# Kernel optimization log

Measured on AMD Instinct MI355X. Metric: run time of the kernel, lower is better.

The kernel has to match this reference:

```python
"""One inference step (prompt group + sample group) of a hybrid decoder layer stack.

Per layer (post-norm with DeepNorm residual scaling, alpha=(2*DEPTH)^(1/4)):
  x <- LN1(alpha*x + 0.5*SwiGLU_1(x))                      (macaron half-step FFN)
  z  = x @ w_in -> [C | B | h | p | g_a | g_p]            (one combined input projection)
  y_a = B * conv3_causal(C * h)                           (short gated conv branch, width D_CONV)
  y_p = scale * blockdiag_linear(mean_trailing_w(p) - p)  (multi-scale pooling branch, windows 2/4/8/16)
  m   = sigmoid(g_a) * y_a + sigmoid(g_p) * y_p            (per-channel gated merge, D_MODEL wide)
  x <- LN2(alpha*x + m @ w_out)
  x <- LN3(alpha*x + 0.5*SwiGLU_2(x))                      (macaron half-step FFN)

Inputs:
  x_prompt   (BATCH, SEQ, D_MODEL)        positions 0..SEQ-1
  x_sample   (DEC_BATCH, DEC_SEQ, D_MODEL) positions PAST_LEN..PAST_LEN+DEC_SEQ-1
  state_conv (DEPTH, DEC_BATCH, CONV_WIDTH-1, D_CONV)  last 2 conv-input rows (C*h)
  state_pool (DEPTH, DEC_BATCH, POOL_STATE, D_POOL)    last 15 pooling-input rows (p)
  weights with a leading DEPTH axis.
Returns the tuple
  (y_prompt        (BATCH, SEQ, D_MODEL),
   y_sample        (DEC_BATCH, DEC_SEQ, D_MODEL),
   conv_prompt     (DEPTH, BATCH, CONV_WIDTH-1, D_CONV),
   pool_prompt     (DEPTH, BATCH, POOL_STATE, D_POOL),
   conv_sample     (DEPTH, DEC_BATCH, CONV_WIDTH-1, D_CONV),
   pool_sample     (DEPTH, DEC_BATCH, POOL_STATE, D_POOL))
"""
import jax, jax.numpy as jnp
from jax import lax

D_MODEL = 1024
BATCH = 8
SEQ = 2048
DEPTH = 1
DEC_BATCH = 128
DEC_SEQ = 1
PAST_LEN = 16384

D_CONV = D_MODEL
D_POOL = D_MODEL // 2
N_POOL_GROUPS = 4
POOL_GROUP = D_POOL // N_POOL_GROUPS
POOL_OUT_GROUP = D_MODEL // N_POOL_GROUPS
POOL_WINDOWS = (2, 4, 8, 16)
POOL_STATE = max(POOL_WINDOWS) - 1
CONV_WIDTH = 3
D_FF = ((8 * D_MODEL // 3 + 127) // 128) * 128
ALPHA = (2.0 * DEPTH) ** 0.25
BETA = (8.0 * DEPTH) ** -0.25
LN_EPS = 1e-5
SPLITS = [D_CONV, 2 * D_CONV, 3 * D_CONV, 3 * D_CONV + D_POOL, 3 * D_CONV + D_POOL + D_MODEL]
D_IN = 3 * D_CONV + D_POOL + 2 * D_MODEL


def layer_norm(x, g, b):
    xf = x.astype(jnp.float32)
    mu = jnp.mean(xf, axis=-1, keepdims=True)
    var = jnp.mean(jnp.square(xf - mu), axis=-1, keepdims=True)
    y = (xf - mu) * lax.rsqrt(var + LN_EPS)
    return (y * g.astype(jnp.float32) + b.astype(jnp.float32)).astype(x.dtype)


def swiglu(x, wg, wu, wd):
    hid = jax.nn.silu(jnp.einsum('btd,df->btf', x, wg)) * jnp.einsum('btd,df->btf', x, wu)
    return jnp.einsum('btf,fd->btd', hid, wd)


def short_conv(u_ext, conv_w, t_new):
    out = conv_w[0] * u_ext[:, 0:t_new]
    for k in range(1, CONV_WIDTH):
        out = out + conv_w[k] * u_ext[:, k:k + t_new]
    return out


def multiscale_pool(p_ext, pos0, t_new):
    pf = p_ext.astype(jnp.float32)
    bsz = pf.shape[0]
    cs = jnp.concatenate([jnp.zeros((bsz, 1, D_POOL), jnp.float32), jnp.cumsum(pf, axis=1)], axis=1)
    pos = pos0 + jnp.arange(t_new)
    outs = []
    for g, w in enumerate(POOL_WINDOWS):
        sl = slice(g * POOL_GROUP, (g + 1) * POOL_GROUP)
        hi = cs[:, POOL_STATE + 1:POOL_STATE + 1 + t_new, sl]
        lo = cs[:, POOL_STATE + 1 - w:POOL_STATE + 1 - w + t_new, sl]
        cnt = jnp.minimum(pos + 1, w).astype(jnp.float32)[None, :, None]
        outs.append((hi - lo) / cnt)
    mean = jnp.concatenate(outs, axis=-1)
    return (mean - pf[:, POOL_STATE:]).astype(p_ext.dtype)


def hybrid_layer(x, conv_state, pool_state, pos0, ln1_g, ln1_b, ffn1_wg, ffn1_wu, ffn1_wd,
                 w_in, conv_w, pool_w, pool_scale, w_out, ln2_g, ln2_b,
                 ffn2_wg, ffn2_wu, ffn2_wd, ln3_g, ln3_b):
    bsz, t_new, _ = x.shape
    x = layer_norm(ALPHA * x + 0.5 * swiglu(x, ffn1_wg, ffn1_wu, ffn1_wd), ln1_g, ln1_b)
    z = jnp.einsum('btd,de->bte', x, w_in)
    c_g, b_g, h, p, g_a, g_p = jnp.split(z, SPLITS, axis=-1)
    u = c_g * h
    u_ext = jnp.concatenate([conv_state.astype(u.dtype), u], axis=1)
    y_a = b_g * short_conv(u_ext, conv_w, t_new)
    p_ext = jnp.concatenate([pool_state.astype(p.dtype), p], axis=1)
    q = multiscale_pool(p_ext, pos0, t_new)
    y_p = jnp.einsum('btgc,gce->btge', q.reshape(bsz, t_new, N_POOL_GROUPS, POOL_GROUP), pool_w)
    y_p = y_p.reshape(bsz, t_new, D_MODEL) * pool_scale
    m = jax.nn.sigmoid(g_a) * y_a + jax.nn.sigmoid(g_p) * y_p
    x = layer_norm(ALPHA * x + jnp.einsum('btd,de->bte', m, w_out), ln2_g, ln2_b)
    x = layer_norm(ALPHA * x + 0.5 * swiglu(x, ffn2_wg, ffn2_wu, ffn2_wd), ln3_g, ln3_b)
    return x, u_ext[:, -(CONV_WIDTH - 1):], p_ext[:, -POOL_STATE:]


def setup_inputs(seed: int = 0) -> dict:
    key = jax.random.key(seed)
    ks = jax.random.split(key, 24)
    f32 = jnp.float32
    nrm = lambda k, shape, s: jax.random.normal(k, shape, f32) * s
    L = DEPTH
    return {
        "x_prompt": nrm(ks[0], (BATCH, SEQ, D_MODEL), 1.0),
        "x_sample": nrm(ks[1], (DEC_BATCH, DEC_SEQ, D_MODEL), 1.0),
        "state_conv": nrm(ks[2], (L, DEC_BATCH, CONV_WIDTH - 1, D_CONV), 1.0),
        "state_pool": nrm(ks[3], (L, DEC_BATCH, POOL_STATE, D_POOL), 1.0),
        "ln1_g": 1.0 + nrm(ks[4], (L, D_MODEL), 0.02),
        "ln1_b": nrm(ks[5], (L, D_MODEL), 0.02),
        "ffn1_wg": nrm(ks[6], (L, D_MODEL, D_FF), D_MODEL ** -0.5),
        "ffn1_wu": nrm(ks[7], (L, D_MODEL, D_FF), D_MODEL ** -0.5),
        "ffn1_wd": nrm(ks[8], (L, D_FF, D_MODEL), BETA * D_FF ** -0.5),
        "w_in": nrm(ks[9], (L, D_MODEL, D_IN), D_MODEL ** -0.5),
        "conv_w": nrm(ks[10], (L, CONV_WIDTH, D_CONV), CONV_WIDTH ** -0.5),
        "pool_w": nrm(ks[11], (L, N_POOL_GROUPS, POOL_GROUP, POOL_OUT_GROUP), POOL_GROUP ** -0.5),
        "pool_scale": 1.0 + nrm(ks[12], (L, D_MODEL), 0.02),
        "w_out": nrm(ks[13], (L, D_MODEL, D_MODEL), BETA * D_MODEL ** -0.5),
        "ln2_g": 1.0 + nrm(ks[14], (L, D_MODEL), 0.02),
        "ln2_b": nrm(ks[15], (L, D_MODEL), 0.02),
        "ffn2_wg": nrm(ks[16], (L, D_MODEL, D_FF), D_MODEL ** -0.5),
        "ffn2_wu": nrm(ks[17], (L, D_MODEL, D_FF), D_MODEL ** -0.5),
        "ffn2_wd": nrm(ks[18], (L, D_FF, D_MODEL), BETA * D_FF ** -0.5),
        "ln3_g": 1.0 + nrm(ks[19], (L, D_MODEL), 0.02),
        "ln3_b": nrm(ks[20], (L, D_MODEL), 0.02),
    }


def reference(x_prompt, x_sample, state_conv, state_pool, ln1_g, ln1_b, ffn1_wg, ffn1_wu, ffn1_wd,
              w_in, conv_w, pool_w, pool_scale, w_out, ln2_g, ln2_b,
              ffn2_wg, ffn2_wu, ffn2_wd, ln3_g, ln3_b):
    bp = x_prompt.shape[0]
    yp, ys = x_prompt, x_sample
    conv_p, pool_p, conv_s, pool_s = [], [], [], []
    for l in range(DEPTH):
        w = (ln1_g[l], ln1_b[l], ffn1_wg[l], ffn1_wu[l], ffn1_wd[l], w_in[l], conv_w[l], pool_w[l],
             pool_scale[l], w_out[l], ln2_g[l], ln2_b[l], ffn2_wg[l], ffn2_wu[l], ffn2_wd[l],
             ln3_g[l], ln3_b[l])
        zc = jnp.zeros((bp, CONV_WIDTH - 1, D_CONV), yp.dtype)
        zp = jnp.zeros((bp, POOL_STATE, D_POOL), yp.dtype)
        yp, cp, pp = hybrid_layer(yp, zc, zp, 0, *w)
        ys, cs_, ps_ = hybrid_layer(ys, state_conv[l], state_pool[l], PAST_LEN, *w)
        conv_p.append(cp); pool_p.append(pp); conv_s.append(cs_); pool_s.append(ps_)
    return (yp, ys, jnp.stack(conv_p), jnp.stack(pool_p), jnp.stack(conv_s), jnp.stack(pool_s))
```

## Files before the change

### kernel.hip

```cpp
#include <hip/hip_runtime.h>
#include <hip/hip_cooperative_groups.h>
#include <cstdio>
#include <cstdint>
namespace cg = cooperative_groups;

#define LAS __attribute__((address_space(3)))
typedef unsigned short bf16_t;
typedef short bf16x8 __attribute__((ext_vector_type(8)));
typedef float f32x4 __attribute__((ext_vector_type(4)));
typedef float f32x2 __attribute__((ext_vector_type(2)));
typedef unsigned u32x4 __attribute__((ext_vector_type(4)));
typedef unsigned u32x2 __attribute__((ext_vector_type(2)));

constexpr int D = 1024, FF = 2816, NGU = 2 * FF, NIN = 5632, DP = 512;
constexpr int SEQ = 2048, NB = 8, MPR = NB * SEQ, MS = 128, MT = MPR + MS, MPAD = 16640;
constexpr int ZLD = 3584;
constexpr float ALPHA = 1.18920711500272f;
constexpr float LN_EPS = 1e-5f;
constexpr size_t MiB = 1u << 20;
constexpr size_t WS_CTL = 0, WS_WGU1 = 1 * MiB, WS_WD1 = 12 * MiB, WS_WIN = 17 * MiB + 512 * 1024, WS_WOUT = 28 * MiB + 512 * 1024, WS_WGU2 = 30 * MiB + 512 * 1024,
                 WS_WD2 = 41 * MiB + 512 * 1024, WS_PW = 47 * MiB, WS_RA = 48 * MiB, WS_RC = 80 * MiB + 512 * 1024, WS_RB = 113 * MiB, WS_END = 227 * MiB;
static_assert(WS_RA + (size_t)MPAD * D * 2 <= WS_RC && WS_RC + (size_t)MPAD * D * 2 <= WS_RB && WS_RB + (size_t)MPAD * ZLD * 2 <= WS_END, "ws map");
constexpr size_t OUT_CONVP = (size_t)MT * D, OUT_POOLP = OUT_CONVP + (size_t)NB * 2 * D, OUT_CONVS = OUT_POOLP + (size_t)NB * 15 * DP, OUT_POOLS = OUT_CONVS + (size_t)MS * 2 * D,
                 OUT_END = OUT_POOLS + (size_t)MS * 15 * DP;
constexpr int LDS_BYTES = 147456;
constexpr int NPHASE = 11;

__device__ __forceinline__ unsigned cvt_pk_bf16(float lo, float hi) { unsigned r; asm volatile("v_cvt_pk_bf16_f32 %0, %1, %2" : "=v"(r) : "v"(lo), "v"(hi)); return r; }
__device__ __forceinline__ float bf_lo(unsigned w) { return __uint_as_float(w << 16); }
__device__ __forceinline__ float bf_hi(unsigned w) { return __uint_as_float(w & 0xffff0000u); }
__device__ __forceinline__ float sigmoidf_(float x) { return __builtin_amdgcn_rcpf(1.0f + __builtin_amdgcn_exp2f(x * -1.44269504088896f)); }
#define LDS_WAIT() asm volatile("s_waitcnt lgkmcnt(0)" ::: "memory")

namespace pg8 {
constexpr int BM = 256, BK = 64, HALF = 128, HTB = HALF * BK * 2, STAGE_BYTES = 8 * HTB, NXCD = 8, WGM = 8;
__host__ __device__ __forceinline__ int lds_byte(int r, int c) { const int st = (r >> 4) * 2 + (c >> 5), rr = r & 15, cc = c & 31, ob = rr * 64 + cc * 2; return st * 1024 + (ob ^ (((ob >> 9) & 1) << 5)); }
__host__ __device__ __forceinline__ void stage_rc(int b, int& R, int& C) { const int st = b / 1024, sb = b % 1024, swz = sb ^ (((sb >> 9) & 1) << 5); R = (st >> 1) * 16 + swz / 64; C = (st & 1) * 32 + (swz % 64) / 2; }
struct Unit { int pm, pn; };
struct Gemm { const bf16_t* A; const bf16_t* Bt; int M, N, K; };
struct StaticOrder {
    int nM, nN, nwg, G, c;
    __host__ __device__ void init(int M, int N, int G_, int c_) { nM = M / BM; nN = N / BM; nwg = nM * nN; G = G_; c = c_; }
    __host__ __device__ bool next(int i, Unit& u) const {
        const long L = (long)i * G + c; if (L >= nwg) return false;
        int wgid = (int)L; { const int q = nwg / NXCD, r = nwg % NXCD, xcd = wgid % NXCD, off = wgid / NXCD; wgid = (xcd < r ? xcd * (q + 1) : r * (q + 1) + (xcd - r) * q) + off; }
        const int nig = WGM * nN, gid = wgid / nig, fm = gid * WGM, gsz = (nM - fm) < WGM ? (nM - fm) : WGM;
        u.pm = fm + ((wgid % nig) % gsz); u.pn = (wgid % nig) / gsz; return true;
    }
};
template <class Epi, bool ALIGN_EPI, bool SP2>
__device__ __forceinline__ void gemm_phase(LAS unsigned char* lds, const Gemm g, const StaticOrder& S, const Epi& E) {
    const int tid = threadIdx.x, wid = __builtin_amdgcn_readfirstlane(tid >> 6), lane = tid & 63, wr = wid >> 2, wc = wid & 3, fr = lane & 15, fq = lane >> 4;
    const int K = g.K, nt = K / BK;
    unsigned voffA[2];
#pragma unroll
    for (int i = 0; i < 2; ++i) { int R, C; stage_rc(tid * 16 + i * 8192, R, C); voffA[i] = (unsigned)(R * K + C) * 2u; }
    const size_t kstep = (size_t)(BK * 2);
    const size_t hstep = (size_t)HALF * K * 2;
    const size_t tstep = 2 * hstep;
    const unsigned ldsw = (unsigned)wid * 1024u;
    const int aoff = lds_byte(wr * 64 + fr, fq * 8), boff = lds_byte(wc * 32 + fr, fq * 8);
#define PG8_SA(b, h) (((b) * 2 + (h)) * HTB)
#define PG8_SB(b, h) ((4 + (b) * 2 + (h)) * HTB)
#define PG8_STAGE(bufoff, gbase) do { _Pragma("unroll") for (int _i = 0; _i < 2; ++_i) \
        __builtin_amdgcn_global_load_lds((const unsigned*)((const char*)(gbase) + voffA[_i]), (LAS unsigned*)(lds + (bufoff) + ldsw + _i * 8192), 16, 0, 0); } while (0)
#define PG8_LDA(dst, b, h) do { _Pragma("unroll") for (int m = 0; m < 4; ++m) _Pragma("unroll") for (int k = 0; k < 2; ++k) dst[m][k] = *(const LAS bf16x8*)(lds + PG8_SA(b, h) + aoff + m * 2048 + k * 1024); } while (0)
#define PG8_LDB(dst, b, h) do { _Pragma("unroll") for (int n = 0; n < 2; ++n) _Pragma("unroll") for (int k = 0; k < 2; ++k) dst[n][k] = *(const LAS bf16x8*)(lds + PG8_SB(b, h) + boff + n * 2048 + k * 1024); } while (0)
#define PG8_MMA(ai, bj, At, Bt) do { __builtin_amdgcn_s_setprio(1); _Pragma("unroll") for (int m = 0; m < 4; ++m) _Pragma("unroll") for (int n = 0; n < 2; ++n) _Pragma("unroll") for (int k = 0; k < 2; ++k) \
        acc[ai][bj][m][n] = __builtin_amdgcn_mfma_f32_16x16x32_bf16(Bt[n][k], At[m][k], acc[ai][bj][m][n], 0, 0, 0); __builtin_amdgcn_s_setprio(0); } while (0)
#define PG8_WAIT_V(n) asm volatile("s_waitcnt vmcnt(" #n ")" ::: "memory")
#define PG8_WAIT_L(n) asm volatile("s_waitcnt lgkmcnt(" #n ")" ::: "memory")
#define PG8_BAR __builtin_amdgcn_s_barrier()
#define PG8_SCHED __builtin_amdgcn_sched_barrier(0)
    Unit cur, nxt; int ui = 0;
    if (!S.next(0, cur)) return;
    f32x4 acc[2][2][4][2];
#pragma unroll
    for (int a = 0; a < 2; ++a)
#pragma unroll
        for (int b = 0; b < 2; ++b)
#pragma unroll
            for (int m = 0; m < 4; ++m)
#pragma unroll
                for (int n = 0; n < 2; ++n) acc[a][b][m][n] = (f32x4){0.f, 0.f, 0.f, 0.f};
    bf16x8 At[4][2], B0[2][2], B1[2][2];
    const char* cA = (const char*)g.A + (size_t)cur.pm * tstep; const char* cB = (const char*)g.Bt + (size_t)cur.pn * tstep;
    if constexpr (SP2) {
        PG8_STAGE(PG8_SB(0, 0), cB); PG8_STAGE(PG8_SB(0, 1), cB + hstep); PG8_STAGE(PG8_SA(0, 0), cA); PG8_STAGE(PG8_SA(0, 1), cA + hstep);
        if (wr == 1) PG8_BAR;
        PG8_WAIT_V(2); PG8_BAR;
        PG8_STAGE(PG8_SB(1, 0), cB + kstep); PG8_STAGE(PG8_SA(1, 0), cA + kstep); PG8_STAGE(PG8_SB(1, 1), cB + hstep + kstep);
        PG8_WAIT_V(6); PG8_BAR;
    } else {
        PG8_STAGE(PG8_SB(0, 0), cB); PG8_STAGE(PG8_SA(0, 0), cA); PG8_STAGE(PG8_SB(0, 1), cB + hstep); PG8_STAGE(PG8_SA(0, 1), cA + hstep);
        if (wr == 1) PG8_BAR;
        PG8_WAIT_V(4); PG8_BAR;
        PG8_STAGE(PG8_SB(1, 0), cB + kstep); PG8_STAGE(PG8_SA(1, 0), cA + kstep); PG8_STAGE(PG8_SB(1, 1), cB + hstep + kstep);
        PG8_WAIT_V(6); PG8_BAR;
    }
    for (;;) {
        const bool has_next = S.next(ui + 1, nxt);
        const char* nA = has_next ? (const char*)g.A + (size_t)nxt.pm * tstep : cA; const char* nB = has_next ? (const char*)g.Bt + (size_t)nxt.pn * tstep : cB;
        for (int t = 0; t < nt; t += 2) {
            const bool last = (t == nt - 2);
            const char* a1 = cA + (size_t)(t + 1) * kstep;
            const char* a2 = last ? nA : cA + (size_t)(t + 2) * kstep; const char* b2 = last ? nB : cB + (size_t)(t + 2) * kstep;
            const char* a3 = a2 + kstep; const char* b3 = b2 + kstep;
            if constexpr (SP2) {
            PG8_LDB(B0, 0, 0); PG8_LDB(B1, 0, 1); PG8_SCHED; PG8_LDA(At, 0, 0); PG8_STAGE(PG8_SA(1, 1), a1 + hstep);
            PG8_WAIT_V(8); PG8_WAIT_L(0); PG8_BAR; PG8_MMA(0, 0, At, B0); PG8_MMA(0, 1, At, B1); PG8_BAR; PG8_SCHED;
            PG8_LDA(At, 0, 1); PG8_STAGE(PG8_SB(0, 0), b2); PG8_STAGE(PG8_SB(0, 1), b2 + hstep); PG8_STAGE(PG8_SA(0, 0), a2);
            PG8_WAIT_V(8); PG8_WAIT_L(0); PG8_BAR; PG8_MMA(1, 0, At, B0); PG8_MMA(1, 1, At, B1); PG8_BAR; PG8_SCHED;
            PG8_LDB(B0, 1, 0); PG8_LDB(B1, 1, 1); PG8_SCHED; PG8_LDA(At, 1, 0); PG8_STAGE(PG8_SA(0, 1), a2 + hstep);
            PG8_WAIT_V(8); PG8_WAIT_L(0); PG8_BAR; PG8_MMA(0, 0, At, B0); PG8_MMA(0, 1, At, B1); PG8_BAR; PG8_SCHED;
            PG8_LDA(At, 1, 1); PG8_STAGE(PG8_SB(1, 0), b3); PG8_STAGE(PG8_SB(1, 1), b3 + hstep); PG8_STAGE(PG8_SA(1, 0), a3);
            PG8_WAIT_V(8); PG8_WAIT_L(0); PG8_BAR; PG8_MMA(1, 0, At, B0); PG8_MMA(1, 1, At, B1); PG8_BAR; PG8_SCHED;
            } else {
            PG8_LDB(B0, 0, 0); PG8_SCHED; PG8_LDA(At, 0, 0); PG8_STAGE(PG8_SA(1, 1), a1 + hstep);
            PG8_WAIT_L(8); PG8_BAR; PG8_WAIT_L(0); PG8_MMA(0, 0, At, B0); PG8_BAR; PG8_SCHED;
            PG8_LDB(B1, 0, 1); PG8_STAGE(PG8_SB(0, 0), b2);
            PG8_BAR; PG8_WAIT_L(0); PG8_MMA(0, 1, At, B1); PG8_BAR;
            PG8_LDA(At, 0, 1); PG8_STAGE(PG8_SA(0, 0), a2);
            PG8_BAR; PG8_WAIT_L(0); PG8_MMA(1, 0, At, B0); PG8_BAR; PG8_SCHED;
            PG8_STAGE(PG8_SB(0, 1), b2 + hstep);
            PG8_WAIT_V(6); PG8_BAR; PG8_MMA(1, 1, At, B1); PG8_BAR;
            PG8_LDB(B0, 1, 0); PG8_SCHED; PG8_LDA(At, 1, 0); PG8_STAGE(PG8_SA(0, 1), a2 + hstep);
            PG8_WAIT_L(8); PG8_BAR; PG8_WAIT_L(0); PG8_MMA(0, 0, At, B0); PG8_BAR; PG8_SCHED;
            PG8_LDB(B1, 1, 1); PG8_STAGE(PG8_SB(1, 0), b3);
            PG8_BAR; PG8_WAIT_L(0); PG8_MMA(0, 1, At, B1); PG8_BAR;
            PG8_LDA(At, 1, 1); PG8_STAGE(PG8_SA(1, 0), a3);
            PG8_BAR; PG8_WAIT_L(0); PG8_MMA(1, 0, At, B0); PG8_BAR; PG8_SCHED;
            PG8_STAGE(PG8_SB(1, 1), b3 + hstep);
            PG8_WAIT_V(6); PG8_BAR; PG8_MMA(1, 1, At, B1); PG8_BAR;
            }
        }
        if constexpr (ALIGN_EPI) { if (wr == 0) PG8_BAR; }
        E(acc, cur, wr, wc, fr, fq);
        if (!has_next) break;
#pragma unroll
        for (int a = 0; a < 2; ++a)
#pragma unroll
            for (int b = 0; b < 2; ++b)
#pragma unroll
                for (int m = 0; m < 4; ++m)
#pragma unroll
                    for (int n = 0; n < 2; ++n) acc[a][b][m][n] = (f32x4){0.f, 0.f, 0.f, 0.f};
        cur = nxt; cA = nA; cB = nB; ++ui;
        if constexpr (ALIGN_EPI) { if (wr == 1) PG8_BAR; }
    }
    PG8_WAIT_V(0);
    if constexpr (!ALIGN_EPI) { if (wr == 0) PG8_BAR; }
    PG8_BAR;
#undef PG8_SA
#undef PG8_SB
#undef PG8_STAGE
#undef PG8_LDA
#undef PG8_LDB
#undef PG8_MMA
#undef PG8_WAIT_V
#undef PG8_WAIT_L
#undef PG8_BAR
#undef PG8_SCHED
}
}

__host__ __device__ __forceinline__ int pair_row(int ch, int w) { return 256 * (ch >> 7) + 128 * ((ch >> 2) & 1) + 32 * ((ch >> 5) & 3) + 16 * w + 4 * ((ch >> 3) & 3) + (ch & 3); }
__host__ __device__ __forceinline__ int plain8_row(int c) { return (c & ~255) + 128 * ((c >> 7) & 1) + 32 * ((c >> 5) & 3) + 16 * ((c >> 2) & 1) + 4 * ((c >> 3) & 3) + (c & 3); }
__device__ __forceinline__ int win_row(int n) {
    if (n < 1024) return pair_row(n, 0);
    if (n < 2048) return 2048 + pair_row(n - 1024, 0);
    if (n < 3072) return pair_row(n - 2048, 1);
    if (n < 3584) return 4096 + plain8_row(n - 3072);
    if (n < 4608) return 2048 + pair_row(n - 3584, 1);
    return 4608 + plain8_row(n - 4608);
}

struct EpiSwiGLU {
    bf16_t* H; int ldh;
    __device__ __forceinline__ void operator()(const f32x4 (&acc)[2][2][4][2], const pg8::Unit& u, int wr, int wc, int fr, int fq) const {
        const int row0 = u.pm * 256 + wr * 64 + fr, col0 = u.pn * 128 + wc * 32 + 8 * fq;
#pragma unroll
        for (int ai = 0; ai < 2; ++ai)
#pragma unroll
            for (int m = 0; m < 4; ++m) {
                bf16_t* rowp = H + (size_t)(row0 + ai * 128 + m * 16) * ldh + col0;
                float h[8];
#pragma unroll
                for (int bj = 0; bj < 2; ++bj)
#pragma unroll
                    for (int j = 0; j < 4; ++j) { const float g = acc[ai][bj][m][0][j], v = acc[ai][bj][m][1][j]; h[bj * 4 + j] = g * sigmoidf_(g) * v; }
                u32x4 w; w.x = cvt_pk_bf16(h[0], h[1]); w.y = cvt_pk_bf16(h[2], h[3]); w.z = cvt_pk_bf16(h[4], h[5]); w.w = cvt_pk_bf16(h[6], h[7]);
                *(u32x4*)rowp = w;
            }
    }
};
struct EpiZ {
    bf16_t* Z; const float* pool_scale;
    __device__ __forceinline__ void operator()(const f32x4 (&acc)[2][2][4][2], const pg8::Unit& u, int wr, int wc, int fr, int fq) const {
        const int row0 = u.pm * 256 + wr * 64 + fr;
        if (u.pn < 16) {
            const bool isu = u.pn < 8;
            const int col0 = (isu ? 128 * u.pn : 1024 + 128 * (u.pn - 8)) + wc * 32 + 8 * fq;
#pragma unroll
            for (int ai = 0; ai < 2; ++ai)
#pragma unroll
                for (int m = 0; m < 4; ++m) {
                    bf16_t* rowp = Z + (size_t)(row0 + ai * 128 + m * 16) * ZLD + col0;
                    float h[8];
#pragma unroll
                    for (int bj = 0; bj < 2; ++bj)
#pragma unroll
                        for (int j = 0; j < 4; ++j) { const float a = acc[ai][bj][m][0][j], b = acc[ai][bj][m][1][j]; h[bj * 4 + j] = isu ? a * b : a * sigmoidf_(b); }
                    u32x4 w; w.x = cvt_pk_bf16(h[0], h[1]); w.y = cvt_pk_bf16(h[2], h[3]); w.z = cvt_pk_bf16(h[4], h[5]); w.w = cvt_pk_bf16(h[6], h[7]);
                    *(u32x4*)rowp = w;
                }
        } else {
            const bool isp = u.pn < 18;
            const int cb = (isp ? 256 * (u.pn - 16) : 256 * (u.pn - 18)) + wc * 32 + 8 * fq;
            const int col0 = (isp ? 2048 : 2560) + cb;
            f32x4 ps[2][2];
#pragma unroll
            for (int bj = 0; bj < 2; ++bj)
#pragma unroll
                for (int n = 0; n < 2; ++n) ps[bj][n] = isp ? (f32x4){1.f, 1.f, 1.f, 1.f} : *(const f32x4*)(pool_scale + cb + 128 * bj + 4 * n);
#pragma unroll
            for (int ai = 0; ai < 2; ++ai)
#pragma unroll
                for (int m = 0; m < 4; ++m) {
                    bf16_t* rowp = Z + (size_t)(row0 + ai * 128 + m * 16) * ZLD + col0;
#pragma unroll
                    for (int bj = 0; bj < 2; ++bj) {
                        float h[8];
#pragma unroll
                        for (int n = 0; n < 2; ++n)
#pragma unroll
                            for (int j = 0; j < 4; ++j) { const float a = acc[ai][bj][m][n][j]; h[n * 4 + j] = isp ? a : sigmoidf_(a) * ps[bj][n][j]; }
                        u32x4 w; w.x = cvt_pk_bf16(h[0], h[1]); w.y = cvt_pk_bf16(h[2], h[3]); w.z = cvt_pk_bf16(h[4], h[5]); w.w = cvt_pk_bf16(h[6], h[7]);
                        *(u32x4*)(rowp + 128 * bj) = w;
                    }
                }
        }
    }
};
struct EpiRes {
    const float* base_p; const float* base_s; float* out; float scale;
    __device__ __forceinline__ void operator()(const f32x4 (&acc)[2][2][4][2], const pg8::Unit& u, int wr, int wc, int fr, int fq) const {
        const int row0 = u.pm * 256 + wr * 64 + fr, col0 = u.pn * 256 + wc * 32 + 4 * fq;
#pragma unroll
        for (int ai = 0; ai < 2; ++ai)
#pragma unroll
            for (int m = 0; m < 4; ++m) {
                const int row = row0 + ai * 128 + m * 16;
                if (row < MT) {
                    const float* bp = (row < MPR ? base_p + (size_t)row * D : base_s + (size_t)(row - MPR) * D) + col0;
                    float* op = out + (size_t)row * D + col0;
#pragma unroll
                    for (int bj = 0; bj < 2; ++bj)
#pragma unroll
                        for (int n = 0; n < 2; ++n) { const f32x4 b = *(const f32x4*)(bp + bj * 128 + n * 16); *(f32x4*)(op + bj * 128 + n * 16) = b * ALPHA + acc[ai][bj][m][n] * scale; }
                }
            }
    }
};

struct Args { const float* in[21]; float* out; unsigned char* ws; int ph_lo, ph_hi; };
enum { I_XP = 0, I_XS, I_SC, I_SP, I_LN1G, I_LN1B, I_WG1, I_WU1, I_WD1, I_WIN, I_CW, I_PW, I_PS, I_WOUT, I_LN2G, I_LN2B, I_WG2, I_WU2, I_WD2, I_LN3G, I_LN3B };

__device__ __forceinline__ float wave_sum(float v) {
#pragma unroll
    for (int o = 1; o < 64; o <<= 1) v += __shfl_xor(v, o);
    return v;
}
__device__ __forceinline__ void transpose_item(const float* W, int K, int N, bf16_t* WT, LAS float* scr, int item, int lane, int mode) {
    const int nblk = N / 32, kb = item / nblk, nb = item % nblk, k0 = 64 * kb, n0 = 32 * nb;
#pragma unroll 8
    for (int i = 0; i < 32; ++i) { const int kk = 2 * i + (lane >> 5); scr[kk * 33 + (lane & 31)] = W[(size_t)(k0 + kk) * N + n0 + (lane & 31)]; }
    LDS_WAIT(); asm volatile("" ::: "memory");
    const int c = lane & 7;
#pragma unroll
    for (int j = 0; j < 4; ++j) { const int n = (lane >> 3) + 8 * j; const LAS float* s = scr + (8 * c) * 33 + n;
        const int nn = n0 + n; const int r = mode == 0 ? nn : mode == 1 ? pair_row(nn, 0) : mode == 2 ? pair_row(nn, 1) : win_row(nn);
        u32x4 o; o.x = cvt_pk_bf16(s[0 * 33], s[1 * 33]); o.y = cvt_pk_bf16(s[2 * 33], s[3 * 33]); o.z = cvt_pk_bf16(s[4 * 33], s[5 * 33]); o.w = cvt_pk_bf16(s[6 * 33], s[7 * 33]);
        *(u32x4*)(WT + (size_t)r * K + k0 + 8 * c) = o; }
    LDS_WAIT(); asm volatile("" ::: "memory");
}

__device__ __forceinline__ void phase_prologue(const Args& a, LAS unsigned char* lds, int vcu, int G, int wave, int lane) {
    unsigned char* ws = a.ws;
    LAS float* scr = (LAS float*)(lds + wave * 16384);
    const int gw = vcu * 8 + wave, NGW = G * 8;
    constexpr int I_GU = (D / 64) * (FF / 32), I_DN = (FF / 64) * (D / 32), I_IN = (D / 64) * (NIN / 32), I_O = (D / 64) * (D / 32), I_P = (128 / 64) * (256 / 32);
    constexpr int NITEMS = 4 * I_GU + 2 * I_DN + I_IN + I_O + 4 * I_P;
    for (int it = gw; it < NITEMS; it += NGW) {
        int r = it;
        if (r < I_GU) { transpose_item(a.in[I_WG1], D, FF, (bf16_t*)(ws + WS_WGU1), scr, r, lane, 1); continue; } r -= I_GU;
        if (r < I_GU) { transpose_item(a.in[I_WU1], D, FF, (bf16_t*)(ws + WS_WGU1), scr, r, lane, 2); continue; } r -= I_GU;
        if (r < I_DN) { transpose_item(a.in[I_WD1], FF, D, (bf16_t*)(ws + WS_WD1), scr, r, lane, 0); continue; } r -= I_DN;
        if (r < I_IN) { transpose_item(a.in[I_WIN], D, NIN, (bf16_t*)(ws + WS_WIN), scr, r, lane, 3); continue; } r -= I_IN;
        if (r < I_O) { transpose_item(a.in[I_WOUT], D, D, (bf16_t*)(ws + WS_WOUT), scr, r, lane, 0); continue; } r -= I_O;
        if (r < I_GU) { transpose_item(a.in[I_WG2], D, FF, (bf16_t*)(ws + WS_WGU2), scr, r, lane, 1); continue; } r -= I_GU;
        if (r < I_GU) { transpose_item(a.in[I_WU2], D, FF, (bf16_t*)(ws + WS_WGU2), scr, r, lane, 2); continue; } r -= I_GU;
        if (r < I_DN) { transpose_item(a.in[I_WD2], FF, D, (bf16_t*)(ws + WS_WD2), scr, r, lane, 0); continue; } r -= I_DN;
        { const int g = r / I_P; transpose_item(a.in[I_PW] + (size_t)g * 128 * 256, 128, 256, (bf16_t*)(ws + WS_PW) + (size_t)g * 256 * 128, scr, r % I_P, lane, 0); }
    }
    const size_t gt = (size_t)vcu * 512 + threadIdx.x, NT = (size_t)G * 512;
    constexpr size_t NCH = (size_t)MT * D / 8, NCHP = (size_t)MPAD * D / 8, NPR = (size_t)MPR * D / 8;
    u32x4* ra = (u32x4*)(ws + WS_RA); u32x4* rc = (u32x4*)(ws + WS_RC);
    for (size_t c = gt; c < NCHP; c += NT) {
        if (c < NCH) {
            const float* src = c < NPR ? a.in[I_XP] + c * 8 : a.in[I_XS] + (c - NPR) * 8;
            const f32x4 v0 = *(const f32x4*)src, v1 = *(const f32x4*)(src + 4);
            u32x4 o; o.x = cvt_pk_bf16(v0[0], v0[1]); o.y = cvt_pk_bf16(v0[2], v0[3]); o.z = cvt_pk_bf16(v1[0], v1[1]); o.w = cvt_pk_bf16(v1[2], v1[3]);
            ra[c] = o;
        } else { ra[c] = (u32x4){0u, 0u, 0u, 0u}; rc[c] = (u32x4){0u, 0u, 0u, 0u}; }
    }
}

__device__ __forceinline__ void phase_ln(float* y, const float* gam, const float* bet, bf16_t* xb, int vcu, int G, int wave, int lane) {
    const int gw = vcu * 8 + wave, NGW = G * 8;
    f32x4 gv[4], bv[4];
#pragma unroll
    for (int j = 0; j < 4; ++j) { gv[j] = *(const f32x4*)(gam + 4 * lane + 256 * j); bv[j] = *(const f32x4*)(bet + 4 * lane + 256 * j); }
    for (int row = gw; row < MT; row += NGW) {
        f32x4* yr = (f32x4*)(y + (size_t)row * D) + lane;
        f32x4 v[4]; float s = 0.f;
#pragma unroll
        for (int j = 0; j < 4; ++j) { v[j] = yr[64 * j]; s += (v[j][0] + v[j][1]) + (v[j][2] + v[j][3]); }
        const float mean = wave_sum(s) * (1.f / D); float s2 = 0.f;
#pragma unroll
        for (int j = 0; j < 4; ++j) { v[j] = v[j] - mean; s2 += (v[j][0] * v[j][0] + v[j][1] * v[j][1]) + (v[j][2] * v[j][2] + v[j][3] * v[j][3]); }
        const float rstd = 1.f / sqrtf(wave_sum(s2) * (1.f / D) + LN_EPS);
#pragma unroll
        for (int j = 0; j < 4; ++j) { v[j] = v[j] * rstd * gv[j] + bv[j]; yr[64 * j] = v[j]; }
        if (xb) { u32x2* o8 = (u32x2*)(xb + (size_t)row * D) + lane;
#pragma unroll
            for (int j = 0; j < 4; ++j) { u32x2 w; w.x = cvt_pk_bf16(v[j][0], v[j][1]); w.y = cvt_pk_bf16(v[j][2], v[j][3]); o8[64 * j] = w; } }
    }
}

__device__ __forceinline__ void phase_mix(const Args& a, LAS unsigned char* lds, int vcu, int G, int wave, int lane) {
    const bf16_t* Z = (const bf16_t*)(a.ws + WS_RB); bf16_t* Mo = (bf16_t*)(a.ws + WS_RA); const bf16_t* PWT = (const bf16_t*)(a.ws + WS_PW);
    const float* sconv = a.in[I_SC]; const float* spool = a.in[I_SP]; const float* cw = a.in[I_CW];
    constexpr int PLD = 136;
    LAS bf16_t* Ps = (LAS bf16_t*)lds;
    LAS bf16_t* Qs = (LAS bf16_t*)(lds + 80 * PLD * 2);
    const int tid = threadIdx.x, fr = lane & 15, fq = lane >> 4;
    for (int item = vcu; item < (MT / 64) * 4; item += G) {
        const int rt = item >> 2, g = item & 3, r0 = rt * 64, w = 2 << g;
        const bool smp = r0 >= MPR; const int t0 = r0 & (SEQ - 1);
        for (int idx = tid; idx < 80 * 16; idx += 512) {
            const int i = idx >> 4, ck = idx & 15; u32x4 v = (u32x4){0u, 0u, 0u, 0u};
            const bool valid = smp ? (i >= 16) : (t0 - 16 + i >= 0);
            if (valid) v = *(const u32x4*)(Z + (size_t)(r0 - 16 + i) * ZLD + 2048 + 128 * g + 8 * ck);
            *(LAS u32x4*)(Ps + i * PLD + 8 * ck) = v;
        }
        __syncthreads();
        for (int idx = tid; idx < 64 * 16; idx += 512) {
            const int i = idx >> 4, ck = idx & 15;
            float s[8], pc[8];
            { const u32x4 v = *(const LAS u32x4*)(Ps + (16 + i) * PLD + 8 * ck);
              pc[0] = bf_lo(v.x); pc[1] = bf_hi(v.x); pc[2] = bf_lo(v.y); pc[3] = bf_hi(v.y); pc[4] = bf_lo(v.z); pc[5] = bf_hi(v.z); pc[6] = bf_lo(v.w); pc[7] = bf_hi(v.w); }
#pragma unroll
            for (int e = 0; e < 8; ++e) s[e] = pc[e];
            float inv;
            if (!smp) {
                for (int j = 1; j < w; ++j) { const u32x4 v = *(const LAS u32x4*)(Ps + (16 + i - j) * PLD + 8 * ck);
                    s[0] += bf_lo(v.x); s[1] += bf_hi(v.x); s[2] += bf_lo(v.y); s[3] += bf_hi(v.y); s[4] += bf_lo(v.z); s[5] += bf_hi(v.z); s[6] += bf_lo(v.w); s[7] += bf_hi(v.w); }
                const int cnt = (t0 + i + 1) < w ? (t0 + i + 1) : w; inv = 1.0f / (float)cnt;
            } else {
                const float* sp = spool + (size_t)(r0 - MPR + i) * 15 * DP + 128 * g + 8 * ck;
                for (int j = 1; j < w; ++j) { const f32x4 v0 = *(const f32x4*)(sp + (size_t)(15 - j) * DP), v1 = *(const f32x4*)(sp + (size_t)(15 - j) * DP + 4);
                    s[0] += v0[0]; s[1] += v0[1]; s[2] += v0[2]; s[3] += v0[3]; s[4] += v1[0]; s[5] += v1[1]; s[6] += v1[2]; s[7] += v1[3]; }
                inv = 1.0f / (float)w;
            }
#pragma unroll
            for (int e = 0; e < 8; ++e) s[e] = s[e] * inv - pc[e];
            u32x4 o; o.x = cvt_pk_bf16(s[0], s[1]); o.y = cvt_pk_bf16(s[2], s[3]); o.z = cvt_pk_bf16(s[4], s[5]); o.w = cvt_pk_bf16(s[6], s[7]);
            *(LAS u32x4*)(Qs + i * PLD + 8 * ck) = o;
        }
        __syncthreads();
        f32x4 acc[4][2];
#pragma unroll
        for (int mt = 0; mt < 4; ++mt)
#pragma unroll
            for (int nt = 0; nt < 2; ++nt) acc[mt][nt] = (f32x4){0.f, 0.f, 0.f, 0.f};
        const bf16_t* wbase = PWT + (size_t)g * 256 * 128 + (size_t)(wave * 32 + fr) * 128 + fq * 8;
#pragma unroll
        for (int ks = 0; ks < 4; ++ks) {
            bf16x8 wf[2], qf[4];
#pragma unroll
            for (int nt = 0; nt < 2; ++nt) wf[nt] = *(const bf16x8*)(wbase + (size_t)nt * 16 * 128 + ks * 32);
#pragma unroll
            for (int mt = 0; mt < 4; ++mt) qf[mt] = *(const LAS bf16x8*)(Qs + (mt * 16 + fr) * PLD + ks * 32 + fq * 8);
#pragma unroll
            for (int mt = 0; mt < 4; ++mt)
#pragma unroll
                for (int nt = 0; nt < 2; ++nt) acc[mt][nt] = __builtin_amdgcn_mfma_f32_16x16x32_bf16(wf[nt], qf[mt], acc[mt][nt], 0, 0, 0);
        }
#pragma unroll
        for (int nt = 0; nt < 2; ++nt) {
            const int e = 256 * g + wave * 32 + nt * 16 + 4 * fq;
            const f32x4 c0 = *(const f32x4*)(cw + e), c1 = *(const f32x4*)(cw + D + e), c2 = *(const f32x4*)(cw + 2 * D + e);
#pragma unroll
            for (int mt = 0; mt < 4; ++mt) {
                const int row = r0 + mt * 16 + fr; const bf16_t* zr = Z + (size_t)row * ZLD;
                const u32x2 uc = *(const u32x2*)(zr + e), bg = *(const u32x2*)(zr + 1024 + e), sg = *(const u32x2*)(zr + 2560 + e);
                f32x4 u0 = (f32x4){bf_lo(uc.x), bf_hi(uc.x), bf_lo(uc.y), bf_hi(uc.y)}, u1, u2;
                if (smp) { const float* sc = sconv + (size_t)(row - MPR) * 2 * D + e; u2 = *(const f32x4*)sc; u1 = *(const f32x4*)(sc + D); }
                else {
                    const int t = row & (SEQ - 1);
                    u1 = (f32x4){0.f, 0.f, 0.f, 0.f}; u2 = u1;
                    if (t >= 1) { const u32x2 x = *(const u32x2*)(zr - ZLD + e); u1 = (f32x4){bf_lo(x.x), bf_hi(x.x), bf_lo(x.y), bf_hi(x.y)}; }
                    if (t >= 2) { const u32x2 x = *(const u32x2*)(zr - 2 * ZLD + e); u2 = (f32x4){bf_lo(x.x), bf_hi(x.x), bf_lo(x.y), bf_hi(x.y)}; }
                }
                const f32x4 conv = c0 * u2 + c1 * u1 + c2 * u0;
                const f32x4 bgf = (f32x4){bf_lo(bg.x), bf_hi(bg.x), bf_lo(bg.y), bf_hi(bg.y)}, sgf = (f32x4){bf_lo(sg.x), bf_hi(sg.x), bf_lo(sg.y), bf_hi(sg.y)};
                const f32x4 mv = bgf * conv + sgf * acc[mt][nt];
                u32x2 o; o.x = cvt_pk_bf16(mv[0], mv[1]); o.y = cvt_pk_bf16(mv[2], mv[3]);
                *(u32x2*)(Mo + (size_t)row * D + e) = o;
            }
        }
        __syncthreads();
    }
    float* out = a.out;
    const size_t gt = (size_t)vcu * 512 + tid, NT = (size_t)G * 512;
    for (size_t i = gt; i < OUT_END - OUT_CONVP; i += NT) {
        const size_t o = OUT_CONVP + i; float v;
        if (o < OUT_POOLP) { const int b = (int)(i / (2 * D)), k = (int)(i / D) & 1, ch = (int)(i % D); v = __uint_as_float((unsigned)Z[(size_t)(b * SEQ + SEQ - 2 + k) * ZLD + ch] << 16); }
        else if (o < OUT_CONVS) { const size_t q = o - OUT_POOLP; const int b = (int)(q / (15 * DP)), r = (int)(q / DP) % 15, c = (int)(q % DP); v = __uint_as_float((unsigned)Z[(size_t)(b * SEQ + SEQ - 15 + r) * ZLD + 2048 + c] << 16); }
        else if (o < OUT_POOLS) { const size_t q = o - OUT_CONVS; const int b = (int)(q / (2 * D)), k = (int)(q / D) & 1, ch = (int)(q % D);
            v = k == 0 ? sconv[(size_t)b * 2 * D + D + ch] : __uint_as_float((unsigned)Z[(size_t)(MPR + b) * ZLD + ch] << 16); }
        else { const size_t q = o - OUT_POOLS; const int b = (int)(q / (15 * DP)), r = (int)(q / DP) % 15, c = (int)(q % DP);
            v = r < 14 ? spool[(size_t)b * 15 * DP + (size_t)(r + 1) * DP + c] : __uint_as_float((unsigned)Z[(size_t)(MPR + b) * ZLD + 2048 + c] << 16); }
        out[o] = v;
    }
}

__global__ void __launch_bounds__(512, 2) fwd_kernel(Args args) {
    extern __shared__ __attribute__((aligned(16))) unsigned char lds_raw[];
    LAS unsigned char* lds = (LAS unsigned char*)lds_raw;
    const int tid = threadIdx.x, lane = tid & 63, wave = __builtin_amdgcn_readfirstlane(tid >> 6);
    const int G = gridDim.x; const int bx = blockIdx.x; const int vcu = (G % 8 == 0) ? (bx % 8) * (G / 8) + bx / 8 : bx;
    const int lo = args.ph_lo, hi = args.ph_hi;
    unsigned char* ws = args.ws;
#define IN(k) (lo <= (k) && (k) < hi)
#define SEAM(k) do { if (IN(k) && IN((k) + 1)) { cg::this_grid().sync(); } } while (0)
    if (IN(0)) { phase_prologue(args, lds, vcu, G, wave, lane); }
    SEAM(0);
    if (IN(1)) { pg8::Gemm g{(const bf16_t*)(ws + WS_RA), (const bf16_t*)(ws + WS_WGU1), MPAD, NGU, D}; pg8::StaticOrder S; S.init(MPAD, NGU, G, bx);
        EpiSwiGLU E{(bf16_t*)(ws + WS_RB), FF}; pg8::gemm_phase<EpiSwiGLU, true, true>(lds, g, S, E); }
    SEAM(1);
    if (IN(2)) { pg8::Gemm g{(const bf16_t*)(ws + WS_RB), (const bf16_t*)(ws + WS_WD1), MPAD, D, FF}; pg8::StaticOrder S; S.init(MPAD, D, G, bx);
        EpiRes E{args.in[I_XP], args.in[I_XS], args.out, 0.5f}; pg8::gemm_phase<EpiRes, true, true>(lds, g, S, E); }
    SEAM(2);
    if (IN(3)) { phase_ln(args.out, args.in[I_LN1G], args.in[I_LN1B], (bf16_t*)(ws + WS_RC), vcu, G, wave, lane); }
    SEAM(3);
    if (IN(4)) { pg8::Gemm g{(const bf16_t*)(ws + WS_RC), (const bf16_t*)(ws + WS_WIN), MPAD, NIN, D}; pg8::StaticOrder S; S.init(MPAD, NIN, G, bx);
        EpiZ E{(bf16_t*)(ws + WS_RB), args.in[I_PS]}; pg8::gemm_phase<EpiZ, true, true>(lds, g, S, E); }
    SEAM(4);
    if (IN(5)) { phase_mix(args, lds, vcu, G, wave, lane); }
    SEAM(5);
    if (IN(6)) { pg8::Gemm g{(const bf16_t*)(ws + WS_RA), (const bf16_t*)(ws + WS_WOUT), MPAD, D, D}; pg8::StaticOrder S; S.init(MPAD, D, G, bx);
        EpiRes E{args.out, args.out + (size_t)MPR * D, args.out, 1.0f}; pg8::gemm_phase<EpiRes, true, true>(lds, g, S, E); }
    SEAM(6);
    if (IN(7)) { phase_ln(args.out, args.in[I_LN2G], args.in[I_LN2B], (bf16_t*)(ws + WS_RC), vcu, G, wave, lane); }
    SEAM(7);
    if (IN(8)) { pg8::Gemm g{(const bf16_t*)(ws + WS_RC), (const bf16_t*)(ws + WS_WGU2), MPAD, NGU, D}; pg8::StaticOrder S; S.init(MPAD, NGU, G, bx);
        EpiSwiGLU E{(bf16_t*)(ws + WS_RB), FF}; pg8::gemm_phase<EpiSwiGLU, true, true>(lds, g, S, E); }
    SEAM(8);
    if (IN(9)) { pg8::Gemm g{(const bf16_t*)(ws + WS_RB), (const bf16_t*)(ws + WS_WD2), MPAD, D, FF}; pg8::StaticOrder S; S.init(MPAD, D, G, bx);
        EpiRes E{args.out, args.out + (size_t)MPR * D, args.out, 0.5f}; pg8::gemm_phase<EpiRes, true, true>(lds, g, S, E); }
    SEAM(9);
    if (IN(10)) { phase_ln(args.out, args.in[I_LN3G], args.in[I_LN3B], nullptr, vcu, G, wave, lane); }
#undef IN
#undef SEAM
}

#ifndef N_LAUNCHES
#define N_LAUNCHES 1
#endif

extern "C" void kernel_launch(void* const* d_in, const int* in_sizes, int n_in, void* d_out, int out_size, void* d_ws, size_t ws_size, hipStream_t stream) {
    static int grid = 0;
    if (grid == 0) {
        if (n_in != 21 || in_sizes[0] != MPR * D || (size_t)out_size != OUT_END || ws_size < WS_END) {
            fprintf(stderr, "kernel_launch: unexpected shapes: n_in %d in0 %d out %d ws %zu\n", n_in, n_in > 0 ? in_sizes[0] : -1, out_size, ws_size); grid = -1; return; }
        int dev = 0, cus = 0, per_cu = 0;
        hipGetDevice(&dev); hipDeviceGetAttribute(&cus, hipDeviceAttributeMultiprocessorCount, dev);
        if (hipFuncSetAttribute((const void*)fwd_kernel, hipFuncAttributeMaxDynamicSharedMemorySize, LDS_BYTES) != hipSuccess) { fprintf(stderr, "kernel_launch: hipFuncSetAttribute failed\n"); grid = -1; return; }
        if (hipOccupancyMaxActiveBlocksPerMultiprocessor(&per_cu, (const void*)fwd_kernel, 512, LDS_BYTES) != hipSuccess || per_cu < 1) { fprintf(stderr, "kernel_launch: occupancy query says %d\n", per_cu); (void)hipGetLastError(); grid = -1; return; }
        grid = cus;
    }
    if (grid < 0) return;
    Args a{};
    for (int i = 0; i < 21; ++i) a.in[i] = (const float*)d_in[i];
    a.out = (float*)d_out; a.ws = (unsigned char*)d_ws;
    if (N_LAUNCHES == 1) {
        a.ph_lo = 0; a.ph_hi = NPHASE;
        void* params[] = {&a};
        hipError_t e = hipLaunchCooperativeKernel((const void*)fwd_kernel, dim3(grid), dim3(512), params, LDS_BYTES, stream);
        if (e != hipSuccess) fprintf(stderr, "cooperative launch failed: %s (grid %d)\n", hipGetErrorString(e), grid);
    } else {
        for (int p = 0; p < NPHASE; ++p) { a.ph_lo = p; a.ph_hi = p + 1; hipLaunchKernelGGL(fwd_kernel, dim3(grid), dim3(512), LDS_BYTES, stream, a); }
    }
}
```

Baseline: 1.332 ms.

## Replace cooperative grid syncs with hierarchical per-XCD atomic barrier

Swaps cg::this_grid().sync() at phase seams for a custom two-level barrier. Blocks first arrive on a per-XCD counter, then one leader per XCD arrives on a top-level counter and releases its local waiters through a generation word. Seam 0 still uses the cooperative sync, after which the barrier has discovered how many blocks each XCD holds. A hipMemsetAsync clears the control region before every launch. This adds a memset launch and spin-wait timeout logic in exchange for cheaper global barriers.

Result: faster. 1.115 ms (-16.3%).

```diff
diff --git a/kernel.hip b/kernel.hip
--- a/kernel.hip
+++ b/kernel.hip
@@ -25,6 +25,10 @@
                  OUT_END = OUT_POOLS + (size_t)MS * 15 * DP;
 constexpr int LDS_BYTES = 147456;
 constexpr int NPHASE = 11;
+#ifndef CG_SEAM
+#define CG_SEAM 0
+#endif
+constexpr size_t CTL_ZERO_BYTES = 256 * 1024;
 
 __device__ __forceinline__ unsigned cvt_pk_bf16(float lo, float hi) { unsigned r; asm volatile("v_cvt_pk_bf16_f32 %0, %1, %2" : "=v"(r) : "v"(lo), "v"(hi)); return r; }
 __device__ __forceinline__ float bf_lo(unsigned w) { return __uint_as_float(w << 16); }
@@ -263,6 +267,68 @@
     }
 };
 
+
+#define XB_TMO      128
+#define XB_XCNT(j)  (256  + 64 * (j))
+#define XB_XSUB(j)  (1280 + 64 * (j))
+#define XB_XGEN(j)  (2304 + 64 * (j))
+#define XB_TOP      3328
+#define XB_TOPGEN   3392
+#define XCD_BAR_WORDS 3456
+#define XB_SPIN_CAP (1u << 20)
+__device__ __forceinline__ unsigned xb_ld(unsigned* p)              { return __hip_atomic_load(p, __ATOMIC_RELAXED, __HIP_MEMORY_SCOPE_AGENT); }
+__device__ __forceinline__ unsigned xb_add(unsigned* p, unsigned v) { return __hip_atomic_fetch_add(p, v, __ATOMIC_RELAXED, __HIP_MEMORY_SCOPE_AGENT); }
+__device__ __forceinline__ unsigned xb_xcc_id() { return (unsigned)__builtin_amdgcn_s_getreg((3 << 11) | 20) & 0xFu; }
+#define XB_SPIN(cond, bar) do { unsigned _sp = 0; while (cond) { __builtin_amdgcn_s_sleep(1); \
+    if ((++_sp & 255u) == 0u) { if (xb_ld(&(bar)[XB_TMO])) break; if (_sp > XB_SPIN_CAP) { atomicAdd(&(bar)[XB_TMO], 1u); break; } } } } while (0)
+struct XcdBarrier { unsigned* bar; unsigned x; volatile LAS unsigned* st; };
+__device__ __forceinline__ XcdBarrier xcd_barrier_post(unsigned* bar, volatile LAS unsigned* st) {
+    XcdBarrier b; b.bar = bar; b.x = xb_xcc_id(); b.st = st;
+    if (threadIdx.x == 0) (void)xb_add(&bar[XB_XCNT(b.x)], 1u);
+    return b;
+}
+__device__ __forceinline__ void xcd_barrier_complete(unsigned* bar, unsigned x, unsigned& nloc, unsigned& nx) {
+    const unsigned G = gridDim.x * gridDim.y * gridDim.z;
+    unsigned sum, cnt, mine, sp = 0u;
+    for (;;) {
+        sum = 0u; cnt = 0u; mine = 0u;
+#pragma unroll
+        for (unsigned j = 0; j < 16; ++j) { const unsigned c = xb_ld(&bar[XB_XCNT(j)]); sum += c; cnt += (c > 0u) ? 1u : 0u; mine = (j == x) ? c : mine; }
+        if (sum == G) break;
+        __builtin_amdgcn_s_sleep(1);
+        if ((++sp & 255u) == 0u) { if (xb_ld(&bar[XB_TMO])) break; if (sp > XB_SPIN_CAP) { atomicAdd(&bar[XB_TMO], 1u); break; } }
+    }
+    nloc = mine > 0u ? mine : 1u; nx = cnt > 0u ? cnt : 1u;
+}
+__device__ __forceinline__ void xcd_barrier(const XcdBarrier& b) {
+    asm volatile("s_waitcnt vmcnt(0)" ::: "memory");
+    __syncthreads();
+    if (threadIdx.x == 0) {
+        unsigned* bar = b.bar;
+        __builtin_amdgcn_s_waitcnt(0);
+        unsigned nloc = b.st[0], nx = b.st[1];
+        if (nloc == 0u) { xcd_barrier_complete(bar, b.x, nloc, nx); b.st[0] = nloc; b.st[1] = nx; }
+        const unsigned old = xb_add(&bar[XB_XSUB(b.x)], 1u);
+        const unsigned gen = old / nloc;
+        if (old + 1u == (gen + 1u) * nloc) {
+            __builtin_amdgcn_fence(__ATOMIC_RELEASE, "agent");
+            asm volatile("s_waitcnt vmcnt(0)" ::: "memory");
+            const unsigned og = xb_add(&bar[XB_TOP], 1u);
+            const unsigned tg = og / nx;
+            if (og + 1u == (tg + 1u) * nx) xb_add(&bar[XB_TOPGEN], 1u);
+            else XB_SPIN(xb_ld(&bar[XB_TOPGEN]) == tg, bar);
+            __builtin_amdgcn_fence(__ATOMIC_ACQUIRE, "agent");
+            xb_add(&bar[XB_XGEN(b.x)], 1u);
+            asm volatile("s_waitcnt vmcnt(0)" ::: "memory");
+        } else {
+            XB_SPIN(xb_ld(&bar[XB_XGEN(b.x)]) == gen, bar);
+            __builtin_amdgcn_fence(__ATOMIC_ACQUIRE, "agent");
+            asm volatile("s_waitcnt vmcnt(0)" ::: "memory");
+        }
+    }
+    __syncthreads();
+}
+
 struct Args { const float* in[21]; float* out; unsigned char* ws; int ph_lo, ph_hi; };
 enum { I_XP = 0, I_XS, I_SC, I_SP, I_LN1G, I_LN1B, I_WG1, I_WU1, I_WD1, I_WIN, I_CW, I_PW, I_PS, I_WOUT, I_LN2G, I_LN2B, I_WG2, I_WU2, I_WD2, I_LN3G, I_LN3B };
 
@@ -444,7 +510,11 @@
     const int lo = args.ph_lo, hi = args.ph_hi;
     unsigned char* ws = args.ws;
 #define IN(k) (lo <= (k) && (k) < hi)
-#define SEAM(k) do { if (IN(k) && IN((k) + 1)) { cg::this_grid().sync(); } } while (0)
+    volatile LAS unsigned* misc = (volatile LAS unsigned*)(lds + 131072 + 512);
+    if (tid < 64) misc[tid] = 0u;
+    __syncthreads();
+    XcdBarrier bar = xcd_barrier_post((unsigned*)(ws + WS_CTL) + 4096, misc + 8);
+#define SEAM(k) do { if (IN(k) && IN((k) + 1)) { if ((k) == CG_SEAM) cg::this_grid().sync(); else xcd_barrier(bar); } } while (0)
     if (IN(0)) { phase_prologue(args, lds, vcu, G, wave, lane); }
     SEAM(0);
     if (IN(1)) { pg8::Gemm g{(const bf16_t*)(ws + WS_RA), (const bf16_t*)(ws + WS_WGU1), MPAD, NGU, D}; pg8::StaticOrder S; S.init(MPAD, NGU, G, bx);
@@ -486,12 +556,13 @@
         if (n_in != 21 || in_sizes[0] != MPR * D || (size_t)out_size != OUT_END || ws_size < WS_END) {
             fprintf(stderr, "kernel_launch: unexpected shapes: n_in %d in0 %d out %d ws %zu\n", n_in, n_in > 0 ? in_sizes[0] : -1, out_size, ws_size); grid = -1; return; }
         int dev = 0, cus = 0, per_cu = 0;
-        hipGetDevice(&dev); hipDeviceGetAttribute(&cus, hipDeviceAttributeMultiprocessorCount, dev);
+        (void)hipGetDevice(&dev); (void)hipDeviceGetAttribute(&cus, hipDeviceAttributeMultiprocessorCount, dev);
         if (hipFuncSetAttribute((const void*)fwd_kernel, hipFuncAttributeMaxDynamicSharedMemorySize, LDS_BYTES) != hipSuccess) { fprintf(stderr, "kernel_launch: hipFuncSetAttribute failed\n"); grid = -1; return; }
         if (hipOccupancyMaxActiveBlocksPerMultiprocessor(&per_cu, (const void*)fwd_kernel, 512, LDS_BYTES) != hipSuccess || per_cu < 1) { fprintf(stderr, "kernel_launch: occupancy query says %d\n", per_cu); (void)hipGetLastError(); grid = -1; return; }
         grid = cus;
     }
     if (grid < 0) return;
+    if (hipMemsetAsync((char*)d_ws + WS_CTL, 0, CTL_ZERO_BYTES, stream) != hipSuccess) { fprintf(stderr, "kernel_launch: memset failed\n"); return; }
     Args a{};
     for (int i = 0; i < 21; ++i) a.in[i] = (const float*)d_in[i];
     a.out = (float*)d_out; a.ws = (unsigned char*)d_ws;
```
